# Kernel optimization log

Hardware: AMD Instinct MI355X
Metric: run time of the kernel (lower is better)

## Reference

```python
"""Hybrid parallel-head-group backbone layer for a flow-matching generator over latent tokens.

Inputs:  x (BATCH, SEQ, D_MODEL) noisy latent tokens (raster order of a (ROWS, GRID_W) grid),
         c (BATCH, D_MODEL) conditioning vector, ctx (BATCH, CTX_LEN, D_MODEL) context tokens,
         c_ctx (D_MODEL,) learned modulation vector for context tokens, plus per-layer weights.
Output:  (BATCH, SEQ, D_MODEL) latent stream after DEPTH layers and a final RMSNorm.

Each layer: adaLN-modulated RMSNorm -> one combined input projection whose columns are split into
(a) a Fourier head group (FNet: Re of 2-D DFT over positions x head channels, then per-head linear) and
(b) a bidirectional S5 head group (complex diagonal SSM, ZOH, associative scan, D skip, GELU-GLU);
concatenated -> one output projection -> gated residual; then adaLN RMSNorm -> SwiGLU -> gated residual.
Context tokens are an un-noised prefix through the same weights, modulated by c_ctx; they only read
context; the latent S5 scans start from the final context states of their own direction.
"""
import math
import jax, jax.numpy as jnp
from jax import lax

D_MODEL = 4096
BATCH = 2
SEQ = 8192
DEPTH = 1

CTX_LEN = 256
GRID_W = 64
MIX_W = D_MODEL
FOURIER_HEADS = 4
FOURIER_W = MIX_W // 2
FOURIER_HEAD_DIM = FOURIER_W // FOURIER_HEADS
S5_W = MIX_W - FOURIER_W
S5_GROUP = 16
S5_GROUPS = S5_W // S5_GROUP
S5_STATE = 64
FFN_HIDDEN = -(-8 * D_MODEL // (3 * 256)) * 256
N_MOD = 6
EPS = 1e-6
DT_MIN = 1e-3
DT_MAX = 1e-1


def rms_norm(x, g):
    xf = x.astype(jnp.float32)
    y = xf * lax.rsqrt(jnp.mean(xf * xf, axis=-1, keepdims=True) + EPS)
    return (y * g.astype(jnp.float32)).astype(x.dtype)


def modulate(h, shift, scale):
    return h * (1 + scale) + shift


def fourier_mixer(u, w_f):
    bsz, length, _ = u.shape
    uh = u.reshape(bsz, length, FOURIER_HEADS, FOURIER_HEAD_DIM).astype(jnp.float32)
    f = jnp.fft.fftn(uh, axes=(1, 3), norm="ortho").real.astype(u.dtype)
    y = jnp.einsum('blhd,hde->blhe', f, w_f)
    return y.reshape(bsz, length, FOURIER_W)


def _ssm_combine(e1, e2):
    a1, b1 = e1
    a2, b2 = e2
    return a1 * a2, a2 * b1 + b2


def s5_scan(u, h0, lam_re, lam_im, log_dt, b_re, b_im, c_re, c_im):
    """One-direction S5 scan. u: (B, L, G, S5_GROUP) float32 in scan order; h0: (B, G, P) complex64.
    Returns Re(C h_t): (B, L, G, S5_GROUP) float32 and the final state (B, G, P)."""
    f32 = jnp.float32
    dt = jnp.exp(log_dt.astype(f32))[:, None]
    lam = lax.complex(jnp.minimum(lam_re.astype(f32), -1e-4), lam_im.astype(f32))
    lam_dt = lam * dt
    lam_bar = jnp.exp(lam_dt)
    b_bar = ((lam_bar - 1) / lam)[..., None] * lax.complex(b_re.astype(f32), b_im.astype(f32))
    c_mat = lax.complex(c_re.astype(f32), c_im.astype(f32))
    steps = jnp.arange(1, GRID_W + 1, dtype=f32)[:, None, None]
    carry_decay = jnp.exp(lam_dt[None] * steps)
    bsz, length, n_groups, group_w = u.shape
    rows = length // GRID_W
    u_rows = jnp.moveaxis(u.reshape(bsz, rows, GRID_W, n_groups, group_w), 1, 0)

    def row_step(h, u_r):
        bu = jnp.einsum('gph,bwgh->bwgp', b_bar, u_r.astype(jnp.complex64))
        a = jnp.broadcast_to(lam_bar, bu.shape)
        _, hs = lax.associative_scan(_ssm_combine, (a, bu), axis=1)
        hs = hs + carry_decay[None] * h[:, None]
        y = jnp.einsum('ghp,bwgp->bwgh', c_mat, hs).real
        return hs[:, -1], y

    h_last, ys = lax.scan(row_step, h0, u_rows)
    return jnp.moveaxis(ys, 0, 1).reshape(bsz, length, n_groups, group_w), h_last


def s5_bidir(u, h0_f, h0_b, lam_re, lam_im, log_dt, b_re, b_im, c_re, c_im, d_skip):
    bsz, length, _ = u.shape
    uf = u.astype(jnp.float32)
    ug = uf.reshape(bsz, length, S5_GROUPS, S5_GROUP)
    y_f, h_f = s5_scan(ug, h0_f, lam_re[0], lam_im[0], log_dt[0], b_re[0], b_im[0], c_re[0], c_im[0])
    y_b, h_b = s5_scan(jnp.flip(ug, 1), h0_b, lam_re[1], lam_im[1], log_dt[1], b_re[1], b_im[1], c_re[1], c_im[1])
    y = (y_f + jnp.flip(y_b, 1)).reshape(bsz, length, S5_W) + d_skip.astype(jnp.float32) * uf
    return y.astype(u.dtype), h_f, h_b


def s5_glu(y, w_a, b_a, w_b, b_b):
    g = jax.nn.gelu(y)
    return (g @ w_a + b_a) * jax.nn.sigmoid(g @ w_b + b_b)


def swiglu(h, w_gate, w_up, w_down):
    return (jax.nn.silu(h @ w_gate) * (h @ w_up)) @ w_down


def setup_inputs(seed: int = 0) -> dict:
    key = jax.random.key(seed)
    ks = jax.random.split(key, 32)
    f32 = jnp.float32
    nrm = lambda k, s, std: jax.random.normal(k, s, f32) * std
    G, P, H = S5_GROUPS, S5_STATE, S5_GROUP
    ada_std = 0.5 * D_MODEL ** -0.5
    lam_im = math.pi * jnp.arange(P, dtype=f32)[None, None, None, :] + nrm(ks[10], (DEPTH, 2, G, P), 0.01)
    return {
        "x": nrm(ks[0], (BATCH, SEQ, D_MODEL), 1.0),
        "c": nrm(ks[1], (BATCH, D_MODEL), 1.0),
        "ctx": nrm(ks[2], (BATCH, CTX_LEN, D_MODEL), 1.0),
        "c_ctx": nrm(ks[3], (D_MODEL,), 1.0),
        "ada_w": nrm(ks[4], (DEPTH, D_MODEL, N_MOD * D_MODEL), ada_std),
        "ada_b": nrm(ks[5], (DEPTH, N_MOD * D_MODEL), 0.01),
        "norm1_g": 1.0 + nrm(ks[6], (DEPTH, D_MODEL), 0.01),
        "norm2_g": 1.0 + nrm(ks[7], (DEPTH, D_MODEL), 0.01),
        "w_in": nrm(ks[8], (DEPTH, D_MODEL, MIX_W), D_MODEL ** -0.5),
        "w_out": nrm(ks[9], (DEPTH, MIX_W, D_MODEL), MIX_W ** -0.5),
        "fourier_w": nrm(ks[11], (DEPTH, FOURIER_HEADS, FOURIER_HEAD_DIM, FOURIER_HEAD_DIM), FOURIER_HEAD_DIM ** -0.5),
        "s5_lam_re": -0.5 + nrm(ks[12], (DEPTH, 2, G, P), 0.01),
        "s5_lam_im": lam_im,
        "s5_log_dt": jax.random.uniform(ks[13], (DEPTH, 2, G), f32, math.log(DT_MIN), math.log(DT_MAX)),
        "s5_b_re": nrm(ks[14], (DEPTH, 2, G, P, H), (2.0 * H) ** -0.5),
        "s5_b_im": nrm(ks[15], (DEPTH, 2, G, P, H), (2.0 * H) ** -0.5),
        "s5_c_re": nrm(ks[16], (DEPTH, 2, G, H, P), (2.0 * P) ** -0.5),
        "s5_c_im": nrm(ks[17], (DEPTH, 2, G, H, P), (2.0 * P) ** -0.5),
        "s5_d": nrm(ks[18], (DEPTH, S5_W), 1.0),
        "glu_w_a": nrm(ks[19], (DEPTH, S5_W, S5_W), S5_W ** -0.5),
        "glu_b_a": nrm(ks[20], (DEPTH, S5_W), 0.01),
        "glu_w_b": nrm(ks[21], (DEPTH, S5_W, S5_W), S5_W ** -0.5),
        "glu_b_b": nrm(ks[22], (DEPTH, S5_W), 0.01),
        "ffn_w_gate": nrm(ks[23], (DEPTH, D_MODEL, FFN_HIDDEN), D_MODEL ** -0.5),
        "ffn_w_up": nrm(ks[24], (DEPTH, D_MODEL, FFN_HIDDEN), D_MODEL ** -0.5),
        "ffn_w_down": nrm(ks[25], (DEPTH, FFN_HIDDEN, D_MODEL), FFN_HIDDEN ** -0.5),
        "final_g": 1.0 + nrm(ks[26], (D_MODEL,), 0.01),
    }


def reference(x, c, ctx, c_ctx, ada_w, ada_b, norm1_g, norm2_g, w_in, w_out, fourier_w,
              s5_lam_re, s5_lam_im, s5_log_dt, s5_b_re, s5_b_im, s5_c_re, s5_c_im, s5_d,
              glu_w_a, glu_b_a, glu_w_b, glu_b_b, ffn_w_gate, ffn_w_up, ffn_w_down, final_g):
    bsz = x.shape[0]
    h_zero = jnp.zeros((bsz, S5_GROUPS, S5_STATE), jnp.complex64)
    for layer in range(DEPTH):
        last = layer == DEPTH - 1
        s5_p = (s5_lam_re[layer], s5_lam_im[layer], s5_log_dt[layer], s5_b_re[layer], s5_b_im[layer],
                s5_c_re[layer], s5_c_im[layer], s5_d[layer])
        glu_p = (glu_w_a[layer], glu_b_a[layer], glu_w_b[layer], glu_b_b[layer])
        ffn_p = (ffn_w_gate[layer], ffn_w_up[layer], ffn_w_down[layer])
        mod = (jax.nn.silu(c) @ ada_w[layer] + ada_b[layer]).reshape(bsz, 1, N_MOD, D_MODEL)
        mod_c = (jax.nn.silu(c_ctx) @ ada_w[layer] + ada_b[layer]).reshape(1, 1, N_MOD, D_MODEL)
        sh1, sc1, g1, sh2, sc2, g2 = (mod[:, :, i] for i in range(N_MOD))
        csh1, csc1, cg1, csh2, csc2, cg2 = (mod_c[:, :, i] for i in range(N_MOD))

        hc = modulate(rms_norm(ctx, norm1_g[layer]), csh1, csc1)
        yc_s, hf_ctx, hb_ctx = s5_bidir(hc @ w_in[layer][:, FOURIER_W:], h_zero, h_zero, *s5_p)

        h = modulate(rms_norm(x, norm1_g[layer]), sh1, sc1)
        z = h @ w_in[layer]
        y_four = fourier_mixer(z[..., :FOURIER_W], fourier_w[layer])
        y_s, _, _ = s5_bidir(z[..., FOURIER_W:], hf_ctx, hb_ctx, *s5_p)
        y_s = s5_glu(y_s, *glu_p)
        x = x + g1 * (jnp.concatenate([y_four, y_s], axis=-1) @ w_out[layer])
        x = x + g2 * swiglu(modulate(rms_norm(x, norm2_g[layer]), sh2, sc2), *ffn_p)

        if not last:
            yc_four = fourier_mixer(hc @ w_in[layer][:, :FOURIER_W], fourier_w[layer])
            yc = jnp.concatenate([yc_four, s5_glu(yc_s, *glu_p)], axis=-1) @ w_out[layer]
            ctx = ctx + cg1 * yc
            ctx = ctx + cg2 * swiglu(modulate(rms_norm(ctx, norm2_g[layer]), csh2, csc2), *ffn_p)
    return rms_norm(x, final_g)
```

## Files before the change

kernel.hip:

```cpp
#include <hip/hip_runtime.h>
#include <cstdio>
#include <cstdint>
#include <cmath>

#define LAS __attribute__((address_space(3)))
#define GAS __attribute__((address_space(1)))
#define HD __host__ __device__ __forceinline__
typedef unsigned short bf16;
typedef short bf16x8 __attribute__((ext_vector_type(8)));
typedef float f32x4 __attribute__((ext_vector_type(4)));
typedef float f32x2 __attribute__((ext_vector_type(2)));
typedef unsigned u32x4 __attribute__((ext_vector_type(4)));
typedef unsigned u32x2 __attribute__((ext_vector_type(2)));

constexpr int DM = 4096, NB = 2, SEQ = 8192, CTXL = 256, FFN = 11008;
constexpr int MTOK = NB * SEQ;
constexpr int MCTX = NB * CTXL;
constexpr int FW = 2048, FH = 4, FHD = 512;
constexpr int SG = 128, SH = 16, SP = 64;
constexpr int CH = 16, NCH = SEQ / CH;
constexpr int LS = 128, LF = 64;
constexpr float EPS = 1e-6f;

#ifndef MK_PER_PHASE
// ... 411 lines not shown
}
__device__ __forceinline__ void xcd_barrier_complete(unsigned* bar, unsigned x, unsigned& nloc, unsigned& nx) {
    const unsigned G = gridDim.x * gridDim.y * gridDim.z;
    unsigned sum, cnt, mine, sp = 0u;
    for (;;) {
        sum = 0u; cnt = 0u; mine = 0u;
#pragma unroll
        for (unsigned j = 0; j < 16; ++j) { const unsigned c = xb_ld(&bar[XB_XCNT(j)]); sum += c; cnt += (c > 0u) ? 1u : 0u; mine = (j == x) ? c : mine; }
        if (sum == G) break;
        __builtin_amdgcn_s_sleep(1);
        if ((++sp & 255u) == 0u) { if (xb_ld(&bar[XB_TMO])) break; if (sp > XB_SPIN_CAP) { atomicAdd(&bar[XB_TMO], 1u); break; } }
    }
    nloc = mine > 0u ? mine : 1u; nx = cnt > 0u ? cnt : 1u;
}
__device__ __forceinline__ void xcd_barrier(const XcdBarrier& b) {
    asm volatile("s_waitcnt vmcnt(0)" ::: "memory");
    __syncthreads();
    if (threadIdx.x == 0) {
        unsigned* bar = b.bar;
        __builtin_amdgcn_s_waitcnt(0);
        unsigned nloc = b.st[0], nx = b.st[1];
        if (nloc == 0u) { xcd_barrier_complete(bar, b.x, nloc, nx); b.st[0] = nloc; b.st[1] = nx; }
        const unsigned old = xb_add(&bar[XB_XSUB(b.x)], 1u);
        const unsigned gen = old / nloc;
        if (old + 1u == (gen + 1u) * nloc) {
            __builtin_amdgcn_fence(__ATOMIC_RELEASE, "agent");
            asm volatile("s_waitcnt vmcnt(0)" ::: "memory");
            const unsigned og = xb_add(&bar[XB_TOP], 1u);
            const unsigned tg = og / nx;
            if (og + 1u == (tg + 1u) * nx) xb_add(&bar[XB_TOPGEN], 1u);
            else XB_SPIN(xb_ld(&bar[XB_TOPGEN]) == tg, bar);
            __builtin_amdgcn_fence(__ATOMIC_ACQUIRE, "agent");
            xb_add(&bar[XB_XGEN(b.x)], 1u);
            asm volatile("s_waitcnt vmcnt(0)" ::: "memory");
        } else {
            XB_SPIN(xb_ld(&bar[XB_XGEN(b.x)]) == gen, bar);
            __builtin_amdgcn_fence(__ATOMIC_ACQUIRE, "agent");
            asm volatile("s_waitcnt vmcnt(0)" ::: "memory");
        }
    }
    __syncthreads();
}

struct Args { const float* in[27]; float* out; unsigned char* ws; int ph_lo, ph_hi; };
struct Frame { LAS unsigned char* lds; volatile LAS unsigned* MISC; gu32* ctl; int tid, lane, wave, vcu, G; };
__device__ __forceinline__ float wave_sum(float v) {
#pragma unroll
    for (int o = 1; o < 64; o <<= 1) v += __shfl_xor(v, o);
    return v;
}

__device__ __forceinline__ void transpose_item64(const float* W, int K, int N, bf16* WT, int k0, int n0, int drow0, LAS bf16* T, int lane) {
    const int r4 = lane >> 4, cg = lane & 15;
    f32x4 v[16];
    const float* wp = W + (size_t)(k0 + 8 * r4) * N + n0 + 4 * cg;
#pragma unroll
    for (int i = 0; i < 16; ++i) v[i] = *(const GAS f32x4*)(wp + (size_t)(32 * (i >> 3) + (i & 7)) * N);
#pragma unroll
    for (int q = 0; q < 2; ++q)
#pragma unroll
        for (int j = 0; j < 4; ++j) {
            u32x4 w; w.x = gg::cvt_pk_bf16(v[8 * q + 0][j], v[8 * q + 1][j]); w.y = gg::cvt_pk_bf16(v[8 * q + 2][j], v[8 * q + 3][j]);
            w.z = gg::cvt_pk_bf16(v[8 * q + 4][j], v[8 * q + 5][j]); w.w = gg::cvt_pk_bf16(v[8 * q + 6][j], v[8 * q + 7][j]);
            *(LAS u32x4*)(T + (4 * cg + j) * 72 + 32 * q + 8 * r4) = w;
        }
    LDS_WAIT(); asm volatile("" ::: "memory");
    const int kc = lane & 7, nl = lane >> 3;
#pragma unroll
    for (int ps = 0; ps < 8; ++ps) { const int n = 8 * ps + nl; const u32x4 w = *(const LAS u32x4*)(T + n * 72 + 8 * kc);
        *(GAS u32x4*)(WT + (size_t)(drow0 + n) * K + k0 + 8 * kc) = w; }
    LDS_WAIT(); asm volatile("" ::: "memory");
}
template <bool ILV>
__device__ __forceinline__ void transpose_matrix(const Frame& F, const float* W, int K, int N, bf16* WT, int ilv_half, int& item_base, int gw, int NGW) {
    LAS bf16* T = (LAS bf16*)(F.lds + RING_OFF + F.wave * 16384);
    const int nblk = N / 64, nitems = (K / 64) * nblk;
    const int first = (gw - (item_base % NGW) + NGW) % NGW;
    for (int it = first; it < nitems; it += NGW) {
        const int kb = it / nblk, nb = it % nblk, k0 = 64 * kb, n0 = 64 * nb;
        const int drow0 = ILV ? (256 * (n0 >> 7) + 128 * ilv_half + (n0 & 127)) : n0;
        transpose_item64(W, K, N, WT, k0, n0, drow0, T, F.lane);
    }
    item_base += nitems;
}

__device__ __forceinline__ void ada_phase(const Frame& F, const float* c, const float* cctx, const float* ada_w, const float* ada_b, float* mod) {
    LAS float* sv = (LAS float*)(F.lds + RING_OFF);
    LAS float* red = (LAS float*)(F.lds + RING_OFF + 49152);
    for (int i = F.tid; i < 3 * DM; i += NWAVES * 64) { const int v = i / DM, k = i % DM; const float x = v < 2 ? c[v * DM + k] : cctx[k]; sv[i] = silu_f(x); }
    __syncthreads();
    const int NCOL = 6 * DM;
    for (int blk = F.vcu; blk < NCOL / 96; blk += F.G) {
        const int n0 = blk * 96;
        const int cg = F.tid % 24, rs = F.tid / 24;
        f32x4 a0 = {0.f, 0.f, 0.f, 0.f}, a1 = a0, a2 = a0;
        if (rs < 21) {
            const float* wp = ada_w + n0 + 4 * cg;
#pragma unroll 8
            for (int k = rs; k < DM; k += 21) {
                const f32x4 w = *(const f32x4*)(wp + (size_t)k * NCOL);
                a0 += w * sv[k]; a1 += w * sv[DM + k]; a2 += w * sv[2 * DM + k];
            }
            LAS float* r = red + (rs * 3) * 96 + 4 * cg;
            *(LAS f32x4*)(r) = a0; *(LAS f32x4*)(r + 96) = a1; *(LAS f32x4*)(r + 192) = a2;
        }
        __syncthreads();
        if (F.tid < 288) {
            const int v = F.tid / 96, n = F.tid % 96; float s = 0.f;
            for (int r = 0; r < 21; ++r) s += red[(r * 3 + v) * 96 + n];
            mod[(size_t)v * NCOL + n0 + n] = s + ada_b[n0 + n];
        }
        __syncthreads();
    }
}

__device__ __forceinline__ void norm_mod_row(const float* xrow, const float* g, const float* sh, const float* sc, bf16* orow, int lane, bf16* xcopy = nullptr) {
    const GAS f32x4* xr = (const GAS f32x4*)xrow + lane;
    f32x4 v[16]; float s = 0.f;
#pragma unroll
    for (int j = 0; j < 16; ++j) { v[j] = xr[64 * j]; s += (v[j].x * v[j].x + v[j].y * v[j].y) + (v[j].z * v[j].z + v[j].w * v[j].w); }
    if (xcopy) { GAS u32x2* c8 = (GAS u32x2*)xcopy + lane;
#pragma unroll
        for (int j = 0; j < 16; ++j) { u32x2 w; w.x = gg::cvt_pk_bf16(v[j].x, v[j].y); w.y = gg::cvt_pk_bf16(v[j].z, v[j].w); c8[64 * j] = w; } }
    const float rstd = 1.f / sqrtf(wave_sum(s) * (1.f / DM) + EPS);
    GAS u32x2* o8 = (GAS u32x2*)orow + lane;
#pragma unroll
    for (int j = 0; j < 16; ++j) {
        const int col = 4 * (lane + 64 * j);
        const f32x4 gg_ = *(const f32x4*)(g + col), shv = *(const f32x4*)(sh + col), scv = *(const f32x4*)(sc + col);
        const f32x4 y = (v[j] * rstd) * gg_ * (scv + 1.f) + shv;
        u32x2 w; w.x = pk2(y.x, y.y); w.y = pk2(y.z, y.w); o8[64 * j] = w;
    }
}
__device__ __forceinline__ void norm_mod_row_b(const bf16* xrow, const float* g, const float* sh, const float* sc, bf16* orow, int lane) {
    const GAS u32x4* xr = (const GAS u32x4*)xrow + lane;
    f32x4 v[8][2]; float s = 0.f;
#pragma unroll
    for (int j = 0; j < 8; ++j) { const u32x4 w = xr[64 * j]; v[j][0] = bf4lo(w); v[j][1] = bf4hi(w);
#pragma unroll
        for (int t = 0; t < 2; ++t) s += (v[j][t].x * v[j][t].x + v[j][t].y * v[j][t].y) + (v[j][t].z * v[j][t].z + v[j][t].w * v[j][t].w); }
    const float rstd = 1.f / sqrtf(wave_sum(s) * (1.f / DM) + EPS);
    GAS u32x4* o = (GAS u32x4*)orow + lane;
#pragma unroll
    for (int j = 0; j < 8; ++j) { const int col = 8 * (lane + 64 * j); f32x4 y[2];
#pragma unroll
        for (int t = 0; t < 2; ++t) { const f32x4 gg_ = *(const f32x4*)(g + col + 4 * t), shv = *(const f32x4*)(sh + col + 4 * t), scv = *(const f32x4*)(sc + col + 4 * t); y[t] = (v[j][t] * rstd) * gg_ * (scv + 1.f) + shv; }
        o[64 * j] = gg::pack8(y[0], y[1]); }
}
__device__ __forceinline__ void stage_mod_lds(const Frame& F, LAS float* P, const float* g, const float* sh, const float* sc, int set) {
    for (int i = F.tid * 4; i < DM; i += NWAVES * 64 * 4) {
        const f32x4 gv = *(const f32x4*)(g + i), sv = *(const f32x4*)(sc + i), hv = *(const f32x4*)(sh + i);
        *(LAS f32x4*)(P + set * 2 * DM + i) = gv * (sv + 1.f); *(LAS f32x4*)(P + set * 2 * DM + DM + i) = hv; }
}
__device__ __forceinline__ void norm_mod_row_lds(const float* xrow, const LAS float* gm, const LAS float* shl, bf16* orow, int lane, bf16* xcopy) {
    const GAS f32x4* xr = (const GAS f32x4*)xrow + lane;
    f32x4 v[16]; float s = 0.f;
#pragma unroll
    for (int j = 0; j < 16; ++j) { v[j] = xr[64 * j]; s += (v[j].x * v[j].x + v[j].y * v[j].y) + (v[j].z * v[j].z + v[j].w * v[j].w); }
    if (xcopy) { GAS u32x2* c8 = (GAS u32x2*)xcopy + lane;
#pragma unroll
        for (int j = 0; j < 16; ++j) { u32x2 w; w.x = gg::cvt_pk_bf16(v[j].x, v[j].y); w.y = gg::cvt_pk_bf16(v[j].z, v[j].w); c8[64 * j] = w; } }
    const float rstd = 1.f / sqrtf(wave_sum(s) * (1.f / DM) + EPS);
    GAS u32x2* o8 = (GAS u32x2*)orow + lane;
#pragma unroll
    for (int j = 0; j < 16; ++j) { const int col = 4 * (lane + 64 * j);
        const f32x4 y = (v[j] * rstd) * *(const LAS f32x4*)(gm + col) + *(const LAS f32x4*)(shl + col);
        u32x2 w; w.x = gg::cvt_pk_bf16(y.x, y.y); w.y = gg::cvt_pk_bf16(y.z, y.w); o8[64 * j] = w; }
}
__device__ __forceinline__ void norm_mod_row_b_lds(const bf16* xrow, const LAS float* gm, const LAS float* shl, bf16* orow, int lane) {
    const GAS u32x4* xr = (const GAS u32x4*)xrow + lane;
    u32x4 w[8]; float s = 0.f;
#pragma unroll
    for (int j = 0; j < 8; ++j) { w[j] = xr[64 * j]; const f32x4 a = bf4lo(w[j]), b = bf4hi(w[j]); s += (a.x * a.x + a.y * a.y) + (a.z * a.z + a.w * a.w) + (b.x * b.x + b.y * b.y) + (b.z * b.z + b.w * b.w); }
    const float rstd = 1.f / sqrtf(wave_sum(s) * (1.f / DM) + EPS);
    GAS u32x4* o = (GAS u32x4*)orow + lane;
#pragma unroll
    for (int j = 0; j < 8; ++j) { const int col = 8 * (lane + 64 * j);
        const f32x4 y0 = (bf4lo(w[j]) * rstd) * *(const LAS f32x4*)(gm + col) + *(const LAS f32x4*)(shl + col), y1 = (bf4hi(w[j]) * rstd) * *(const LAS f32x4*)(gm + col + 4) + *(const LAS f32x4*)(shl + col + 4);
        o[64 * j] = gg::pack8(y0, y1); }
}
__device__ __forceinline__ void norm_row_b2f_load(const bf16* xrow, int lane, u32x2 (&w)[16]) {
    const GAS u32x2* xr = (const GAS u32x2*)xrow + lane;
#pragma unroll
    for (int j = 0; j < 16; ++j) w[j] = xr[64 * j];
}
__device__ __forceinline__ void norm_row_b2f_finish(const u32x2 (&w)[16], const LAS float* gl, float* orow, int lane) {
    float s = 0.f;
#pragma unroll
    for (int j = 0; j < 16; ++j) { const float a0 = __builtin_bit_cast(float, w[j].x << 16), a1 = __builtin_bit_cast(float, w[j].x & 0xffff0000u), a2 = __builtin_bit_cast(float, w[j].y << 16), a3 = __builtin_bit_cast(float, w[j].y & 0xffff0000u);
        s += (a0 * a0 + a1 * a1) + (a2 * a2 + a3 * a3); }
    const float rstd = 1.f / sqrtf(wave_sum(s) * (1.f / DM) + EPS);
#pragma unroll
    for (int j = 0; j < 16; ++j) { const int col = 4 * lane + 256 * j;
        f32x4 v; v.x = __builtin_bit_cast(float, w[j].x << 16); v.y = __builtin_bit_cast(float, w[j].x & 0xffff0000u); v.z = __builtin_bit_cast(float, w[j].y << 16); v.w = __builtin_bit_cast(float, w[j].y & 0xffff0000u);
        *(GAS f32x4*)(orow + col) = (v * rstd) * *(const LAS f32x4*)(gl + col); }
}
__device__ __forceinline__ void norm_row_b2f(const bf16* xrow, const float* g, float* orow, int lane) {
    const GAS u32x4* xr = (const GAS u32x4*)xrow + lane;
    f32x4 v[8][2]; float s = 0.f;
#pragma unroll
    for (int j = 0; j < 8; ++j) { const u32x4 w = xr[64 * j]; v[j][0] = bf4lo(w); v[j][1] = bf4hi(w);
#pragma unroll
        for (int t = 0; t < 2; ++t) s += (v[j][t].x * v[j][t].x + v[j][t].y * v[j][t].y) + (v[j][t].z * v[j][t].z + v[j][t].w * v[j][t].w); }
    const float rstd = 1.f / sqrtf(wave_sum(s) * (1.f / DM) + EPS);
#pragma unroll
    for (int j = 0; j < 8; ++j) { const int col = 8 * (lane + 64 * j);
#pragma unroll
        for (int t = 0; t < 2; ++t) *(GAS f32x4*)(orow + col + 4 * t) = (v[j][t] * rstd) * *(const f32x4*)(g + col + 4 * t); }
}
__device__ __forceinline__ void norm_row_f32(const float* xrow, const float* g, float* orow, int lane) {
    const GAS f32x4* xr = (const GAS f32x4*)xrow + lane;
    f32x4 v[16]; float s = 0.f;
#pragma unroll
    for (int j = 0; j < 16; ++j) { v[j] = xr[64 * j]; s += (v[j].x * v[j].x + v[j].y * v[j].y) + (v[j].z * v[j].z + v[j].w * v[j].w); }
    const float rstd = 1.f / sqrtf(wave_sum(s) * (1.f / DM) + EPS);
    GAS f32x4* o = (GAS f32x4*)orow + lane;
#pragma unroll
    for (int j = 0; j < 16; ++j) { const int col = 4 * (lane + 64 * j); o[64 * j] = (v[j] * rstd) * *(const f32x4*)(g + col); }
}

__device__ __forceinline__ void dft_tables(const Frame& F, bf16* F1, bf16* F2, float* TW) {
    const int gt = F.vcu * (NWAVES * 64) + F.tid, NT = F.G * NWAVES * 64;
    for (int i = gt; i < 256 * 256; i += NT) {
        const int row = i >> 8, col = i & 255, rp = row >> 7, k1 = row & 127, ri = col >> 7, ls = col & 127;
        float s, c; sincos_rev((float)((k1 * ls) & 127) * (1.f / 128.f), s, c);
        const float v = (rp == ri) ? c : (rp == 0 ? s : -s);
        F1[i] = (bf16)f2bf(v);
    }
    for (int i = gt; i < 256 * 512; i += NT) {
        const int row = i >> 9, col = i & 511, j = row >> 6, k2 = row & 63, jp = col >> 7, ri = (col >> 6) & 1, lf = col & 63;
        float s, c; sincos_rev((float)((k2 * lf) & 63) * (1.f / 64.f), s, c);
        F2[i] = (bf16)f2bf(j == jp ? (ri == 0 ? c : s) : 0.f);
    }
    for (int i = gt; i < 8192; i += NT) { float s, c; sincos_rev((float)i * (1.f / 8192.f), s, c); TW[2 * i] = c; TW[2 * i + 1] = -s; }
}
__device__ __forceinline__ void wcs_phase(const Frame& F, const float* fw, bf16* Wcs) {
    LAS float* cs = (LAS float*)(F.lds + RING_OFF);
    for (int i = F.tid; i < 512; i += NWAVES * 64) { float s, c; sincos_rev((float)i * (1.f / 512.f), s, c); cs[2 * i] = c; cs[2 * i + 1] = s; }
    __syncthreads();
    const int gw = F.vcu * NWAVES + F.wave, NGW = F.G * NWAVES;
    for (int it = gw; it < FH * 8 * 64; it += NGW) {
        const int h = it >> 9, db = (it >> 6) & 7, eb = it & 63, d = db * 64 + F.lane, e0 = eb * 8;
        float ac[8], as[8];
#pragma unroll
        for (int j = 0; j < 8; ++j) { ac[j] = 0.f; as[j] = 0.f; }
        const float* wp = fw + (size_t)h * FHD * FHD + e0;
#pragma unroll 2
        for (int m = 0; m < FHD; ++m) {
            const int idx = (m * d) & 511; const float c = cs[2 * idx], s = cs[2 * idx + 1];
            const f32x4 w0 = *(const f32x4*)(wp + (size_t)m * FHD), w1 = *(const f32x4*)(wp + (size_t)m * FHD + 4);
#pragma unroll
            for (int j = 0; j < 4; ++j) { ac[j] += c * w0[j]; as[j] += s * w0[j]; ac[4 + j] += c * w1[j]; as[4 + j] += s * w1[j]; }
        }
        bf16* o = Wcs + (size_t)h * 1024 * FHD + d;
#pragma unroll
        for (int j = 0; j < 8; ++j) { o[(size_t)(e0 + j) * FHD] = (bf16)f2bf(ac[j] * (1.f / 2048.f)); o[(size_t)(512 + e0 + j) * FHD] = (bf16)f2bf(-as[j] * (1.f / 2048.f)); }
    }
}
__device__ __forceinline__ void s5_matrices(const Frame& F, const float* const* in, bf16* SBm, bf16* KCm);

enum { IN_X = 0, IN_C, IN_CTX, IN_CCTX, IN_ADAW, IN_ADAB, IN_N1G, IN_N2G, IN_WIN, IN_WOUT, IN_FW, IN_LRE, IN_LIM, IN_LDT, IN_BRE, IN_BIM, IN_CRE, IN_CIM, IN_SD,
       IN_GWA, IN_GBA, IN_GWB, IN_GBB, IN_WG, IN_WU, IN_WD, IN_FG };

template <class P2, class PF> struct S5TabT { P2 LP, Bb, Cc; PF Kt, dsk; };
template <class P2> HD cpx ldc(P2 p, int i) { const f32x2 v = p[i]; return cpx{v.x, v.y}; }
template <class TT> HD float sb_entry(const TT& T, int row, int col) {
    const int dir = row >> 7, p = (row >> 1) & 63, ri = row & 1, j = col >> 4, hi = col & 15, e = dir == 0 ? 15 - j : j;
    const cpx t = cmul(ldc(T.LP, (dir * 17 + e) * 64 + p), ldc(T.Bb, (dir * 64 + p) * 16 + hi)); return ri == 0 ? t.r : t.i;
}
template <class TT> HD float kc_entry(const TT& T, int row, int col) {
    const int jo = row >> 4, ho = row & 15;
    if (col < 256) { const int i = col >> 4, hi = col & 15;
        if (i < jo) return T.Kt[((0 * 16 + (jo - i)) * 16 + ho) * 16 + hi];
        if (i > jo) return T.Kt[((1 * 16 + (i - jo)) * 16 + ho) * 16 + hi];
        return T.Kt[((0 * 16 + 0) * 16 + ho) * 16 + hi] + T.Kt[((1 * 16 + 0) * 16 + ho) * 16 + hi] + (ho == hi ? T.dsk[ho] : 0.f); }
    const int cc = col - 256, dir = cc >> 7, p = (cc >> 1) & 63, ri = cc & 1, e = dir == 0 ? jo + 1 : 16 - jo;
    const cpx t = cmul(ldc(T.Cc, (dir * 16 + ho) * 64 + p), ldc(T.LP, (dir * 17 + e) * 64 + p)); return ri == 0 ? t.r : -t.i;
}

__device__ __forceinline__ void s5_matrices(const Frame& F, const float* const* in, bf16* SBm, bf16* KCm) {
    LAS f32x2* LP = (LAS f32x2*)(F.lds + RING_OFF);
    LAS f32x2* Bb = (LAS f32x2*)(F.lds + RING_OFF + 17408);
    LAS f32x2* Cc = (LAS f32x2*)(F.lds + RING_OFF + 33792);
    LAS float* Kt = (LAS float*)(F.lds + RING_OFF + 50176);
    LAS float* dsk = (LAS float*)(F.lds + RING_OFF + 82944);
    for (int it = F.vcu; it < SG * 2; it += F.G) {
        const int g = it >> 1, half = it & 1;
        __syncthreads();
        if (F.tid < 128) { const int dir = F.tid >> 6, p = F.tid & 63; const S5P q = s5_param(in[IN_LRE], in[IN_LIM], in[IN_LDT], dir, g, p);
            for (int n = 0; n <= 16; ++n) { const cpx v = s5_pow(q, (float)n); LP[(dir * 17 + n) * 64 + p] = (f32x2){v.r, v.i}; } }
        if (F.tid >= 128 && F.tid < 144) dsk[F.tid - 128] = in[IN_SD][g * 16 + (F.tid - 128)];
        for (int i = F.tid; i < 2 * 64 * 16; i += NWAVES * 64) { const int dir = i >> 10, p = (i >> 4) & 63, h = i & 15;
            const S5P q = s5_param(in[IN_LRE], in[IN_LIM], in[IN_LDT], dir, g, p); const cpx cf = s5_coef(q);
            const size_t bi = (((size_t)dir * SG + g) * SP + p) * SH + h; const cpx v = cmul(cf, cpx{in[IN_BRE][bi], in[IN_BIM][bi]}); Bb[i] = (f32x2){v.r, v.i};
            const int ho = (i >> 6) & 15, pp = i & 63; const size_t ci = (((size_t)dir * SG + g) * SH + ho) * SP + pp; Cc[i] = (f32x2){in[IN_CRE][ci], in[IN_CIM][ci]}; }
        __syncthreads();
        {
            const int dir = F.tid >> 8, tau = (F.tid >> 4) & 15, ho = F.tid & 15; float a[16];
#pragma unroll
            for (int h = 0; h < 16; ++h) a[h] = 0.f;
            for (int p = 0; p < 64; ++p) { const f32x2 c = Cc[(dir * 16 + ho) * 64 + p], l = LP[(dir * 17 + tau) * 64 + p]; const cpx t = cpx{c.x * l.x - c.y * l.y, c.x * l.y + c.y * l.x};
#pragma unroll
                for (int h = 0; h < 16; ++h) { const f32x2 b = Bb[(dir * 64 + p) * 16 + h]; a[h] += t.r * b.x - t.i * b.y; } }
#pragma unroll
            for (int h = 0; h < 16; ++h) Kt[((dir * 16 + tau) * 16 + ho) * 16 + h] = a[h];
        }
        __syncthreads();
        const S5TabT<const LAS f32x2*, const LAS float*> T{LP, Bb, Cc, Kt, dsk};
        bf16* sb = SBm + (size_t)g * 256 * 256 + (size_t)half * 128 * 256; bf16* kc = KCm + (size_t)g * 256 * 512 + (size_t)half * 128 * 512;
        for (int ck = F.tid; ck < 128 * 256 / 8; ck += NWAVES * 64) { const int row = half * 128 + (ck >> 5), c0 = (ck & 31) * 8; u32x4 w;
            w.x = pk2(sb_entry(T, row, c0), sb_entry(T, row, c0 + 1)); w.y = pk2(sb_entry(T, row, c0 + 2), sb_entry(T, row, c0 + 3));
            w.z = pk2(sb_entry(T, row, c0 + 4), sb_entry(T, row, c0 + 5)); w.w = pk2(sb_entry(T, row, c0 + 6), sb_entry(T, row, c0 + 7));
            *(u32x4*)(sb + (size_t)(ck >> 5) * 256 + c0) = w; }
        for (int ck = F.tid; ck < 128 * 512 / 8; ck += NWAVES * 64) { const int row = half * 128 + (ck >> 6), c0 = (ck & 63) * 8; u32x4 w;
            w.x = pk2(kc_entry(T, row, c0), kc_entry(T, row, c0 + 1)); w.y = pk2(kc_entry(T, row, c0 + 2), kc_entry(T, row, c0 + 3));
            w.z = pk2(kc_entry(T, row, c0 + 4), kc_entry(T, row, c0 + 5)); w.w = pk2(kc_entry(T, row, c0 + 6), kc_entry(T, row, c0 + 7));
            *(u32x4*)(kc + (size_t)(ck >> 6) * 512 + c0) = w; }
    }
    __syncthreads();
}

__device__ __forceinline__ void ctx_gemm(const Frame& F, const bf16* HnCtx, const bf16* WinS5, float* Zc) {
    LAS float* part = (LAS float*)(F.lds + RING_OFF);
    const int fr = F.lane & 15, fq = F.lane >> 4;
    for (int t = F.vcu; t < (MCTX / 64) * (2048 / 64); t += F.G) {
        const int mt = t >> 5, ntile = t & 31;
        f32x4 acc[4][4];
#pragma unroll
        for (int a = 0; a < 4; ++a)
#pragma unroll
            for (int b = 0; b < 4; ++b) acc[a][b] = (f32x4){0.f, 0.f, 0.f, 0.f};
        const bf16* ap = HnCtx + (size_t)(mt * 64 + fr) * DM + F.wave * 64 + fq * 16;
        const bf16* bp = WinS5 + (size_t)(ntile * 64 + fr) * DM + F.wave * 64 + fq * 16;
#define CTX_LD(af_, bf_, k_) do { _Pragma("unroll") for (int kk = 0; kk < 2; ++kk) _Pragma("unroll") for (int a = 0; a < 4; ++a) { \
            af_[kk][a] = *(const bf16x8*)(ap + (size_t)a * 16 * DM + ((k_) >> 1) * 512 + kk * 8); bf_[kk][a] = *(const bf16x8*)(bp + (size_t)a * 16 * DM + ((k_) >> 1) * 512 + kk * 8); } } while (0)
#define CTX_MM(af_, bf_) do { _Pragma("unroll") for (int kk = 0; kk < 2; ++kk) _Pragma("unroll") for (int a = 0; a < 4; ++a) _Pragma("unroll") for (int b = 0; b < 4; ++b) \
            acc[a][b] = __builtin_amdgcn_mfma_f32_16x16x32_bf16(bf_[kk][b], af_[kk][a], acc[a][b], 0, 0, 0); } while (0)
        {
            bf16x8 af0[2][4], bf0[2][4], af1[2][4], bf1[2][4];
            CTX_LD(af0, bf0, 0);
#pragma unroll
            for (int k = 0; k < 16; k += 4) {
                CTX_LD(af1, bf1, k + 2);
                CTX_MM(af0, bf0);
                if (k + 4 < 16) CTX_LD(af0, bf0, k + 4);
                CTX_MM(af1, bf1);
            }
        }
#undef CTX_LD
#undef CTX_MM
        __syncthreads();
#pragma unroll
        for (int a = 0; a < 4; ++a)
#pragma unroll
            for (int b = 0; b < 4; ++b) *(LAS f32x4*)(part + ((size_t)F.wave * 64 + a * 16 + fr) * 64 + ((b * 16 + 4 * fq) ^ (fr * 4))) = acc[a][b];
        __syncthreads();
        for (int i = F.tid; i < 64 * 64 / 4; i += NWAVES * 64) { const int r = i >> 4, c4 = (i & 15) * 4, sw = r * 64 + (c4 ^ ((r & 15) * 4));
            f32x4 s = *(LAS f32x4*)(part + sw);
#pragma unroll
            for (int w = 1; w < 8; ++w) s += *(LAS f32x4*)(part + (size_t)w * 4096 + sw); *(f32x4*)(Zc + (size_t)(mt * 64 + r) * 2048 + ntile * 64 + c4) = s; }
        __syncthreads();
    }
}

__device__ __forceinline__ void carry_phase(const Frame& F, const float* const* in, const float* Zc, const bf16* Sst, bf16* UH, const bf16* SBm) {
    LAS float* uc = (LAS float*)(F.lds + RING_OFF);
    LAS bf16* Sbuf = (LAS bf16*)(F.lds + RING_OFF + 32768);
    LAS bf16* Hbuf = (LAS bf16*)(F.lds + RING_OFF + 65536);
    LAS float* Scx = (LAS float*)(F.lds + RING_OFF + 65536);
    for (int bg = F.vcu; bg < NB * SG; bg += F.G) {
        const int b = bg / SG, g = bg % SG;
        __syncthreads();
        const int fr = F.lane & 15, fq = F.lane >> 4;
        bf16x8 sbf[2][8];
        { const bf16* sp = SBm + (size_t)g * 65536 + (size_t)(F.wave * 32 + fr) * 256 + fq * 8;
#pragma unroll
          for (int nb = 0; nb < 2; ++nb)
#pragma unroll
              for (int s = 0; s < 8; ++s) sbf[nb][s] = *(const bf16x8*)(sp + nb * 16 * 256 + s * 32); }
        { const int s = F.tid >> 1, hf = F.tid & 1; const float* zp = Zc + (size_t)(b * CTXL + s) * 2048 + g * 16 + hf * 8; LAS float* up = uc + (s >> 4) * 260 + (s & 15) * 16 + hf * 8;
          *(LAS f32x4*)up = *(const f32x4*)zp; *(LAS f32x4*)(up + 4) = *(const f32x4*)(zp + 4); }
        __syncthreads();
        {
            f32x4 acc[2] = {(f32x4){0.f, 0.f, 0.f, 0.f}, (f32x4){0.f, 0.f, 0.f, 0.f}};
#pragma unroll
            for (int s = 0; s < 8; ++s) {
                const f32x4 u0 = *(LAS f32x4*)(uc + fr * 260 + s * 32 + fq * 8), u1 = *(LAS f32x4*)(uc + fr * 260 + s * 32 + fq * 8 + 4);
                const bf16x8 af = __builtin_bit_cast(bf16x8, gg::pack8(u0, u1));
#pragma unroll
                for (int nb = 0; nb < 2; ++nb) acc[nb] = __builtin_amdgcn_mfma_f32_16x16x32_bf16(sbf[nb][s], af, acc[nb], 0, 0, 0);
            }
#pragma unroll
            for (int nb = 0; nb < 2; ++nb) *(LAS f32x4*)(Scx + fr * 260 + F.wave * 32 + nb * 16 + 4 * fq) = acc[nb];
        }
        __syncthreads();
        const int dir = F.wave & 1, seg = F.wave >> 1, p = F.lane;
        const S5P q = s5_param(in[IN_LRE], in[IN_LIM], in[IN_LDT], dir, g, p);
        cpx H{0.f, 0.f}; const cpx l16 = s5_pow(q, 16.f);
        if (seg == 0) {
#pragma unroll
            for (int cc = 0; cc < 16; ++cc) { const int c = dir == 0 ? cc : 15 - cc; const f32x2 sv = *(LAS f32x2*)(Scx + c * 260 + dir * 128 + 2 * p);
                H = cpx{__builtin_fmaf(l16.r, H.r, __builtin_fmaf(-l16.i, H.i, sv.x)), __builtin_fmaf(l16.r, H.i, __builtin_fmaf(l16.i, H.r, sv.y))}; }
        }
        const bf16* sbase = Sst + ((size_t)g * 1024 + (size_t)b * NCH) * 256;
        bf16* hbase = UH + ((size_t)g * 1024 + (size_t)b * NCH) * 512 + 256;
#define CARRY_SRC(pc_, i_) (sbase + (size_t)((((F.tid + (i_) * 512) >> 10) == 0) ? 64 * (pc_) + (((F.tid + (i_) * 512) >> 4) & 63) : NCH - 1 - 64 * (pc_) - (((F.tid + (i_) * 512) >> 4) & 63)) * 256 + ((F.tid + (i_) * 512) >> 10) * 128 + ((F.tid + (i_) * 512) & 15) * 8)
        u32x4 pre[4];
#pragma unroll
        for (int i = 0; i < 4; ++i) pre[i] = *(const u32x4*)CARRY_SRC(0, i);
        for (int pc = 0; pc < 8; ++pc) {
// ... 41 lines not shown
    F.ctl = (gu32*)(ws + WS_CTL);
    for (int u = F.tid; u < (LDS_BYTES - LDSCTL_OFF) / 4; u += NWAVES * 64) ((LAS unsigned*)(F.lds + LDSCTL_OFF))[u] = 0u;
    __syncthreads();
    XcdBarrier bar; bar.bar = (unsigned*)(F.ctl + CW_BAR); bar.x = 0; bar.st = nullptr;
    if (!MK_PER_PHASE) bar = xcd_barrier_post((unsigned*)(F.ctl + CW_BAR), F.MISC + 8);
#define GRID_BAR() do { if (MK_PER_PHASE) { if (F.tid == 0) __hip_atomic_store(F.ctl + CW_TMO, 0xBADBA0u, RLX_AGENT); } else { xcd_barrier(bar); } } while (0)
    const int lo = args.ph_lo, hi = args.ph_hi;
#ifndef MK_PHASE_MASK
#define MK_PHASE_MASK 0xFFFF
#endif
#define IN(k) (((MK_PHASE_MASK >> (k)) & 1) && lo <= (k) && (k) < hi)
#define BOTH(k) (IN(k) && IN((k) + 1))
#ifndef MK_DUP
#define MK_DUP (-1)
#endif
#define REP(k) _Pragma("unroll") for (int rep_ = 0; rep_ < ((MK_DUP == (k)) ? 2 : 1); ++rep_)

    float* mod = (float*)(ws + WS_MOD);
    bf16* Win_t = (bf16*)(ws + WS_WIN); bf16* Wout_t = (bf16*)(ws + WS_WOUT); bf16* Wglu_t = (bf16*)(ws + WS_WGLU);
    bf16* Wgu_t = (bf16*)(ws + WS_WGU); bf16* Wdn_t = (bf16*)(ws + WS_WDN);
    bf16* Hn = (bf16*)(ws + WS_HN); bf16* Hid = (bf16*)(ws + WS_HID); bf16* CAT = (bf16*)(ws + WS_CAT); bf16* Gb = (bf16*)(ws + WS_G);
    bf16* ZF = (bf16*)(ws + WS_ZF); bf16* UH = (bf16*)(ws + WS_UH); bf16* Sst = (bf16*)(ws + WS_SST);
    float* Zc = (float*)(ws + WS_ZC); bf16* XR = (bf16*)(ws + WS_XR);
    const float* x = args.in[IN_X];
    float* out = args.out;
    const int gw = F.vcu * NWAVES + F.wave, NGW = F.G * NWAVES;

    if (IN(0)) { REP(0) {
#define P0_MEM() do { int ib = 0; \
        transpose_matrix<false>(F, args.in[IN_WIN], DM, DM, Win_t, 0, ib, gw, NGW); \
        transpose_matrix<false>(F, args.in[IN_WOUT], DM, DM, Wout_t, 0, ib, gw, NGW); \
        transpose_matrix<true>(F, args.in[IN_GWA], 2048, 2048, Wglu_t, 0, ib, gw, NGW); \
        transpose_matrix<true>(F, args.in[IN_GWB], 2048, 2048, Wglu_t, 1, ib, gw, NGW); \
        transpose_matrix<true>(F, args.in[IN_WG], DM, FFN, Wgu_t, 0, ib, gw, NGW); \
        transpose_matrix<true>(F, args.in[IN_WU], DM, FFN, Wgu_t, 1, ib, gw, NGW);         \
        __syncthreads(); \
        ada_phase(F, args.in[IN_C], args.in[IN_CCTX], args.in[IN_ADAW], args.in[IN_ADAB], mod); } while (0)
#define P0_CMP() do { dft_tables(F, (bf16*)(ws + WS_F1), (bf16*)(ws + WS_F2), (float*)(ws + WS_TW)); \
        wcs_phase(F, args.in[IN_FW], (bf16*)(ws + WS_WCS)); \
        s5_matrices(F, args.in, (bf16*)(ws + WS_SB), (bf16*)(ws + WS_KC)); } while (0)
        if (F.vcu & 1) { P0_MEM(); __syncthreads(); P0_CMP(); } else { P0_CMP(); __syncthreads(); P0_MEM(); }
#undef P0_MEM
#undef P0_CMP
        }
        if (BOTH(0)) GRID_BAR();
    }
    if (IN(1)) { REP(1) {
        { LAS float* P = (LAS float*)(F.lds + RING_OFF);
          __syncthreads();
          stage_mod_lds(F, P, args.in[IN_N1G], mod, mod + DM, 0); stage_mod_lds(F, P, args.in[IN_N1G], mod + (size_t)6 * DM, mod + (size_t)6 * DM + DM, 1);
          stage_mod_lds(F, P, args.in[IN_N1G], mod + (size_t)12 * DM, mod + (size_t)12 * DM + DM, 2);
          __syncthreads();
          for (int m = gw; m < MTOK + MCTX; m += NGW) {
              if (m < MTOK) { const int b = m / SEQ; norm_mod_row_lds(x + (size_t)m * DM, P + b * 2 * DM, P + b * 2 * DM + DM, Hn + (size_t)m * DM, F.lane, XR + (size_t)m * DM); }
              else norm_mod_row_lds(args.in[IN_CTX] + (size_t)(m - MTOK) * DM, P + 2 * 2 * DM, P + 2 * 2 * DM + DM, Hn + (size_t)m * DM, F.lane, nullptr);
          }
          __syncthreads(); }
        }
        if (BOTH(1)) GRID_BAR();
    }
    if (IN(2)) { REP(2) {
        gg::Gemm g{(const char*)Hn, (const char*)Win_t, DM * 2, DM * 2, DM / 64};
        gg::Order2D S; S.init(MTOK / 256, DM / 256, F.G, (int)blockIdx.x, g.lda, g.ldb);
        Epi1<EpiZ> E{EpiZ{ZF, UH}};
        gg::gemm_phase<Epi1<EpiZ>, gg::Order2D, true>(F.lds + RING_OFF, g, S, E);
        REP(21) ctx_gemm(F, Hn + (size_t)MTOK * DM, Win_t + (size_t)FW * DM, Zc);
        }
        if (BOTH(2)) GRID_BAR();
    }
    if (IN(3)) { {
        REP(30) { const gg::Gemm g = gemm_S(ws); gg::OrderS5 S{F.G, (int)blockIdx.x, (size_t)256 * 256 * 2}; Epi1<EpiS> E{EpiS{Sst}};
          gg::gemm_phase<Epi1<EpiS>, gg::OrderS5, true>(F.lds + RING_OFF, g, S, E); }
#if MK_FOURIER
        REP(31) { const gg::Gemm g = gemm_F1(ws); gg::OrderF1 S{F.G, (int)blockIdx.x}; Epi1<EpiF1> E{EpiF1{(bf16*)(ws + WS_X1)}};
          gg::gemm_phase<Epi1<EpiF1>, gg::OrderF1, true>(F.lds + RING_OFF, g, S, E); }
#endif
        }
        if (BOTH(3)) GRID_BAR();
    }
    if (IN(4)) { {
        REP(40) carry_phase(F, args.in, Zc, Sst, UH, (const bf16*)(ws + WS_SB));
#if MK_FOURIER
        REP(41) { const gg::Gemm g = gemm_F2(ws); gg::OrderLin S{1024, F.G, (int)blockIdx.x, (size_t)256 * 512}; EpiPairA<EpiF2> E{EpiF2{(bf16*)(ws + WS_X2), (const float*)(ws + WS_TW)}};
          gg::gemm_phase<EpiPairA<EpiF2>, gg::OrderLin, true>(F.lds + RING_OFF, g, S, E); }
#endif
        }
        if (BOTH(4)) GRID_BAR();
    }
    if (IN(5)) { {
        REP(50) { const gg::Gemm g = gemm_Y(ws); gg::OrderS5 S{F.G, (int)blockIdx.x, (size_t)256 * 512 * 2}; Epi1<EpiY> E{EpiY{Gb}};
          gg::gemm_phase<Epi1<EpiY>, gg::OrderS5, true>(F.lds + RING_OFF, g, S, E); }
#if MK_FOURIER
        REP(51) { const gg::Gemm g = gemm_F3(ws); gg::OrderLin S{512, F.G, (int)blockIdx.x, (size_t)256 * 1024}; Epi1<EpiF3> E{EpiF3{CAT}};
          gg::gemm_phase<Epi1<EpiF3>, gg::OrderLin, true, true>(F.lds + RING_OFF, g, S, E); }
#endif
        }
        if (BOTH(5)) GRID_BAR();
    }
    if (IN(6)) { REP(6) {
        gg::Gemm g = gemm_GLU(ws);
        gg::Order2D S; S.init(MTOK / 256, 4096 / 256, F.G, (int)blockIdx.x, g.lda, g.ldb);
        EpiGluDrv E{EpiGLU{CAT, args.in[IN_GBA], args.in[IN_GBB]}};
        gg::gemm_phase<EpiGluDrv, gg::Order2D, true>(F.lds + RING_OFF, g, S, E);
        }
        if (BOTH(6)) GRID_BAR();
    }
    if (IN(7)) { REP(7) {
#if MK_FOURIER
        gg::Gemm g{(const char*)CAT, (const char*)Wout_t, DM * 2, DM * 2, DM / 64};
#else
        gg::Gemm g{(const char*)(CAT + FW), (const char*)(Wout_t + FW), DM * 2, DM * 2, FW / 64};
#endif
        gg::Order2D S; S.init(MTOK / 256, DM / 256, F.G, (int)blockIdx.x, g.lda, g.ldb);
        EpiResidB E{XR, mod + 2 * DM, 6 * DM};
        gg::gemm_phase<EpiResidB, gg::Order2D, true>(F.lds + RING_OFF, g, S, E);
        }
        if (BOTH(7)) GRID_BAR();
    }
    if (IN(8)) { REP(8) {
        { LAS float* P = (LAS float*)(F.lds + RING_OFF);
          __syncthreads();
          stage_mod_lds(F, P, args.in[IN_N2G], mod + 3 * DM, mod + 4 * DM, 0); stage_mod_lds(F, P, args.in[IN_N2G], mod + (size_t)6 * DM + 3 * DM, mod + (size_t)6 * DM + 4 * DM, 1);
          __syncthreads();
          for (int m = gw; m < MTOK; m += NGW) { const int b = m / SEQ; norm_mod_row_b_lds(XR + (size_t)m * DM, P + b * 2 * DM, P + b * 2 * DM + DM, Hn + (size_t)m * DM, F.lane); }
          __syncthreads(); }
        }
        if (BOTH(8)) GRID_BAR();
    }
    if (IN(9)) { REP(9) {
        gg::Gemm g{(const char*)Hn, (const char*)Wgu_t, DM * 2, DM * 2, DM / 64};
        gg::Order2D S; S.init(MTOK / 256, 2 * FFN / 256, F.G, (int)blockIdx.x, g.lda, g.ldb);
        EpiPairB<EpiSwiGLU> E{EpiSwiGLU{Hid}};
        gg::gemm_phase<EpiPairB<EpiSwiGLU>, gg::Order2D, true>(F.lds + RING_OFF, g, S, E);
        {
            const int rem = S.nwg % F.G, c = (int)blockIdx.x;
            if (rem == 0 || c >= rem) { int ib2 = 0; transpose_matrix<false>(F, args.in[IN_WD], FFN, DM, Wdn_t, 0, ib2, ((rem == 0 ? c : c - rem) * NWAVES + F.wave), (rem == 0 ? F.G : F.G - rem) * NWAVES); }
        }
        }
        if (BOTH(9)) GRID_BAR();
    }
    if (IN(10)) {
        gg::Gemm g{(const char*)Hid, (const char*)Wdn_t, FFN * 2, FFN * 2, FFN / 64};
        gg::Order2D S; S.init(MTOK / 256, DM / 256, F.G, (int)blockIdx.x, g.lda, g.ldb);
        EpiResidB E{XR, mod + 5 * DM, 6 * DM};
        gg::gemm_phase<EpiResidB, gg::Order2D, true>(F.lds + RING_OFF, g, S, E);
        if (BOTH(10)) GRID_BAR();
    }
    if (IN(11)) {
        const bool poison = (__hip_atomic_load(F.ctl + CW_TMO, RLX_AGENT) != 0u) || (__hip_atomic_load((gu32*)((unsigned*)(F.ctl + CW_BAR) + XB_TMO), RLX_AGENT) != 0u);
        LAS float* gl = (LAS float*)(F.lds + RING_OFF);
        __syncthreads();
        for (int i = F.tid * 4; i < DM; i += NWAVES * 64 * 4) *(LAS f32x4*)(gl + i) = *(const f32x4*)(args.in[IN_FG] + i);
        __syncthreads();
        u32x2 wc_[16], wn_[16];
        if (gw < MTOK) norm_row_b2f_load(XR + (size_t)gw * DM, F.lane, wc_);
        for (int m = gw; m < MTOK; m += NGW) {
            const bool more = m + NGW < MTOK;
            if (more) norm_row_b2f_load(XR + (size_t)(m + NGW) * DM, F.lane, wn_);
            norm_row_b2f_finish(wc_, gl, out + (size_t)m * DM, F.lane);
            if (poison && F.lane == 0) out[(size_t)m * DM] = __builtin_nanf("");
            if (more) {
#pragma unroll
                for (int j = 0; j < 16; ++j) wc_[j] = wn_[j];
            }
        }
    }
#undef IN
#undef BOTH
}

extern "C" void kernel_launch(void* const* d_in, const int* in_sizes, int n_in, void* d_out, int out_size, void* d_ws, size_t ws_size, hipStream_t stream) {
    static int grid = 0;
    if (grid == 0) {
        if (n_in != 27 || out_size != MTOK * DM || ws_size < WS_END) { fprintf(stderr, "kernel_launch: unexpected shapes (n_in %d out %d ws %zu need %zu)\n", n_in, out_size, ws_size, (size_t)WS_END); grid = -1; return; }
        int dev = 0, cus = 0, per_cu = 0;
        if (hipGetDevice(&dev) != hipSuccess || hipDeviceGetAttribute(&cus, hipDeviceAttributeMultiprocessorCount, dev) != hipSuccess) { grid = -1; return; }
        if (hipFuncSetAttribute((const void*)mk_fwd, hipFuncAttributeMaxDynamicSharedMemorySize, LDS_BYTES) != hipSuccess) { fprintf(stderr, "kernel_launch: hipFuncSetAttribute failed\n"); grid = -1; return; }
        if (hipOccupancyMaxActiveBlocksPerMultiprocessor(&per_cu, (const void*)mk_fwd, NWAVES * 64, LDS_BYTES) != hipSuccess || per_cu < 1)
            fprintf(stderr, "kernel_launch: occupancy query reports %d\n", per_cu);
        (void)hipGetLastError();
        grid = cus;
    }
    if (grid < 0) return;
    (void)in_sizes;
    if (hipMemsetAsync((char*)d_ws + WS_CTL, 0, CTL_ZERO_BYTES, stream) != hipSuccess) return;
    Args a{};
    for (int i = 0; i < 27; ++i) a.in[i] = (const float*)d_in[i];
    a.out = (float*)d_out; a.ws = (unsigned char*)d_ws;
#if MK_PER_PHASE
    for (int p = 0; p < NPHASE; ++p) { a.ph_lo = p; a.ph_hi = p + 1; hipLaunchKernelGGL(mk_fwd, dim3(grid), dim3(NWAVES * 64), LDS_BYTES, stream, a); }
#else
    a.ph_lo = 0; a.ph_hi = NPHASE;
    hipLaunchKernelGGL(mk_fwd, dim3(grid), dim3(NWAVES * 64), LDS_BYTES, stream, a);
#endif
}
```

Before: 5.266 ms.

## Widen norm-mod stores via DPP pair merge, stage Fourier weights in LDS, drop final-norm prefetch

In the modulated RMSNorm row routine, adjacent lanes exchange packed bf16 halves through DPP so each lane writes one 16-byte store instead of two 8-byte ones. The wcs weight-precompute phase now stages 256-row slabs of the Fourier head weights into LDS, shared by all waves in a block, and uses packed cos/sin f32x2 accumulation instead of per-wave global loads. The final-norm loop drops its software prefetch of the next row in favour of a simpler single-row load, trading latency hiding for fewer live registers. These are unrelated local changes, and the added block barriers in wcs_phase assume every wave in a block runs the same number of iterations.

```diff
diff --git a/kernel.hip b/kernel.hip
--- a/kernel.hip
+++ b/kernel.hip
@@ -587,20 +587,28 @@
         const f32x4 gv = *(const f32x4*)(g + i), sv = *(const f32x4*)(sc + i), hv = *(const f32x4*)(sh + i);
         *(LAS f32x4*)(P + set * 2 * DM + i) = gv * (sv + 1.f); *(LAS f32x4*)(P + set * 2 * DM + DM + i) = hv; }
 }
+__device__ __forceinline__ u32x4 pair_merge(const u32x2 aj, const u32x2 aj1, bool even) {
+    const u32x2 snd = even ? aj1 : aj; u32x2 rcv;
+    rcv.x = (unsigned)__builtin_amdgcn_update_dpp(0, (int)snd.x, 0xB1, 0xf, 0xf, false); rcv.y = (unsigned)__builtin_amdgcn_update_dpp(0, (int)snd.y, 0xB1, 0xf, 0xf, false);
+    u32x4 o; if (even) { o.x = aj.x; o.y = aj.y; o.z = rcv.x; o.w = rcv.y; } else { o.x = rcv.x; o.y = rcv.y; o.z = aj1.x; o.w = aj1.y; } return o;
+}
 __device__ __forceinline__ void norm_mod_row_lds(const float* xrow, const LAS float* gm, const LAS float* shl, bf16* orow, int lane, bf16* xcopy) {
     const GAS f32x4* xr = (const GAS f32x4*)xrow + lane;
     f32x4 v[16]; float s = 0.f;
 #pragma unroll
     for (int j = 0; j < 16; ++j) { v[j] = xr[64 * j]; s += (v[j].x * v[j].x + v[j].y * v[j].y) + (v[j].z * v[j].z + v[j].w * v[j].w); }
-    if (xcopy) { GAS u32x2* c8 = (GAS u32x2*)xcopy + lane;
-#pragma unroll
-        for (int j = 0; j < 16; ++j) { u32x2 w; w.x = gg::cvt_pk_bf16(v[j].x, v[j].y); w.y = gg::cvt_pk_bf16(v[j].z, v[j].w); c8[64 * j] = w; } }
+    const bool even = (lane & 1) == 0;
+    const int ocol = even ? 4 * lane : 4 * (lane - 1) + 256;
+    if (xcopy) {
+#pragma unroll
+        for (int j = 0; j < 16; j += 2) { u32x2 a, b; a.x = gg::cvt_pk_bf16(v[j].x, v[j].y); a.y = gg::cvt_pk_bf16(v[j].z, v[j].w); b.x = gg::cvt_pk_bf16(v[j + 1].x, v[j + 1].y); b.y = gg::cvt_pk_bf16(v[j + 1].z, v[j + 1].w);
+            *(GAS u32x4*)(xcopy + ocol + 256 * j) = pair_merge(a, b, even); } }
     const float rstd = 1.f / sqrtf(wave_sum(s) * (1.f / DM) + EPS);
-    GAS u32x2* o8 = (GAS u32x2*)orow + lane;
-#pragma unroll
-    for (int j = 0; j < 16; ++j) { const int col = 4 * (lane + 64 * j);
-        const f32x4 y = (v[j] * rstd) * *(const LAS f32x4*)(gm + col) + *(const LAS f32x4*)(shl + col);
-        u32x2 w; w.x = gg::cvt_pk_bf16(y.x, y.y); w.y = gg::cvt_pk_bf16(y.z, y.w); o8[64 * j] = w; }
+#pragma unroll
+    for (int j = 0; j < 16; j += 2) { u32x2 a, b;
+        { const int col = 4 * (lane + 64 * j); const f32x4 y = (v[j] * rstd) * *(const LAS f32x4*)(gm + col) + *(const LAS f32x4*)(shl + col); a.x = gg::cvt_pk_bf16(y.x, y.y); a.y = gg::cvt_pk_bf16(y.z, y.w); }
+        { const int col = 4 * (lane + 64 * (j + 1)); const f32x4 y = (v[j + 1] * rstd) * *(const LAS f32x4*)(gm + col) + *(const LAS f32x4*)(shl + col); b.x = gg::cvt_pk_bf16(y.x, y.y); b.y = gg::cvt_pk_bf16(y.z, y.w); }
+        *(GAS u32x4*)(orow + ocol + 256 * j) = pair_merge(a, b, even); }
 }
 __device__ __forceinline__ void norm_mod_row_b_lds(const bf16* xrow, const LAS float* gm, const LAS float* shl, bf16* orow, int lane) {
     const GAS u32x4* xr = (const GAS u32x4*)xrow + lane;
@@ -614,15 +622,11 @@
         const f32x4 y0 = (bf4lo(w[j]) * rstd) * *(const LAS f32x4*)(gm + col) + *(const LAS f32x4*)(shl + col), y1 = (bf4hi(w[j]) * rstd) * *(const LAS f32x4*)(gm + col + 4) + *(const LAS f32x4*)(shl + col + 4);
         o[64 * j] = gg::pack8(y0, y1); }
 }
-__device__ __forceinline__ void norm_row_b2f_load(const bf16* xrow, int lane, u32x2 (&w)[16]) {
+__device__ __forceinline__ void norm_row_b2f_lds(const bf16* xrow, const LAS float* gl, float* orow, int lane) {
     const GAS u32x2* xr = (const GAS u32x2*)xrow + lane;
-#pragma unroll
-    for (int j = 0; j < 16; ++j) w[j] = xr[64 * j];
-}
-__device__ __forceinline__ void norm_row_b2f_finish(const u32x2 (&w)[16], const LAS float* gl, float* orow, int lane) {
-    float s = 0.f;
-#pragma unroll
-    for (int j = 0; j < 16; ++j) { const float a0 = __builtin_bit_cast(float, w[j].x << 16), a1 = __builtin_bit_cast(float, w[j].x & 0xffff0000u), a2 = __builtin_bit_cast(float, w[j].y << 16), a3 = __builtin_bit_cast(float, w[j].y & 0xffff0000u);
+    u32x2 w[16]; float s = 0.f;
+#pragma unroll
+    for (int j = 0; j < 16; ++j) { w[j] = xr[64 * j]; const float a0 = __builtin_bit_cast(float, w[j].x << 16), a1 = __builtin_bit_cast(float, w[j].x & 0xffff0000u), a2 = __builtin_bit_cast(float, w[j].y << 16), a3 = __builtin_bit_cast(float, w[j].y & 0xffff0000u);
         s += (a0 * a0 + a1 * a1) + (a2 * a2 + a3 * a3); }
     const float rstd = 1.f / sqrtf(wave_sum(s) * (1.f / DM) + EPS);
 #pragma unroll
@@ -671,26 +675,35 @@
 }
 __device__ __forceinline__ void wcs_phase(const Frame& F, const float* fw, bf16* Wcs) {
     LAS float* cs = (LAS float*)(F.lds + RING_OFF);
+    LAS float* Wl = (LAS float*)(F.lds + RING_OFF + 4096);
     for (int i = F.tid; i < 512; i += NWAVES * 64) { float s, c; sincos_rev((float)i * (1.f / 512.f), s, c); cs[2 * i] = c; cs[2 * i + 1] = s; }
     __syncthreads();
-    const int gw = F.vcu * NWAVES + F.wave, NGW = F.G * NWAVES;
-    for (int it = gw; it < FH * 8 * 64; it += NGW) {
-        const int h = it >> 9, db = (it >> 6) & 7, eb = it & 63, d = db * 64 + F.lane, e0 = eb * 8;
-        float ac[8], as[8];
-#pragma unroll
-        for (int j = 0; j < 8; ++j) { ac[j] = 0.f; as[j] = 0.f; }
-        const float* wp = fw + (size_t)h * FHD * FHD + e0;
-#pragma unroll 2
-        for (int m = 0; m < FHD; ++m) {
-            const int idx = (m * d) & 511; const float c = cs[2 * idx], s = cs[2 * idx + 1];
-            const f32x4 w0 = *(const f32x4*)(wp + (size_t)m * FHD), w1 = *(const f32x4*)(wp + (size_t)m * FHD + 4);
-#pragma unroll
-            for (int j = 0; j < 4; ++j) { ac[j] += c * w0[j]; as[j] += s * w0[j]; ac[4 + j] += c * w1[j]; as[4 + j] += s * w1[j]; }
-        }
+    for (int it0 = F.vcu * NWAVES; it0 < FH * 8 * 64; it0 += F.G * NWAVES) {
+        const int it = it0 + F.wave, h = it >> 9, db = (it >> 6) & 7, d = db * 64 + F.lane, ew0 = (it0 & 63) * 8;
+        f32x2 acc[8];
+#pragma unroll
+        for (int j = 0; j < 8; ++j) acc[j] = (f32x2){0.f, 0.f};
+        for (int mh = 0; mh < 2; ++mh) {
+            __syncthreads();
+            { const float* src = fw + (size_t)h * FHD * FHD + (size_t)(mh * 256) * FHD + ew0;
+#pragma unroll
+              for (int p = 0; p < 8; ++p) { const int idx = F.tid + p * 512, r = idx >> 4, c4 = (idx & 15) * 4; *(LAS f32x4*)(Wl + r * 64 + c4) = *(const f32x4*)(src + (size_t)r * FHD + c4); } }
+            __syncthreads();
+            const LAS float* wl = Wl + F.wave * 8;
+#pragma unroll 4
+            for (int mm = 0; mm < 256; ++mm) {
+                const int m = mh * 256 + mm, idx = (m * d) & 511; const f32x2 c2 = *(const LAS f32x2*)(cs + 2 * idx);
+                const f32x4 w0 = *(const LAS f32x4*)(wl + mm * 64), w1 = *(const LAS f32x4*)(wl + mm * 64 + 4);
+                acc[0] += c2 * (f32x2){w0.x, w0.x}; acc[1] += c2 * (f32x2){w0.y, w0.y}; acc[2] += c2 * (f32x2){w0.z, w0.z}; acc[3] += c2 * (f32x2){w0.w, w0.w};
+                acc[4] += c2 * (f32x2){w1.x, w1.x}; acc[5] += c2 * (f32x2){w1.y, w1.y}; acc[6] += c2 * (f32x2){w1.z, w1.z}; acc[7] += c2 * (f32x2){w1.w, w1.w};
+            }
+        }
+        const int e0 = (it & 63) * 8;
         bf16* o = Wcs + (size_t)h * 1024 * FHD + d;
 #pragma unroll
-        for (int j = 0; j < 8; ++j) { o[(size_t)(e0 + j) * FHD] = (bf16)f2bf(ac[j] * (1.f / 2048.f)); o[(size_t)(512 + e0 + j) * FHD] = (bf16)f2bf(-as[j] * (1.f / 2048.f)); }
-    }
+        for (int j = 0; j < 8; ++j) { o[(size_t)(e0 + j) * FHD] = (bf16)f2bf(acc[j].x * (1.f / 2048.f)); o[(size_t)(512 + e0 + j) * FHD] = (bf16)f2bf(-acc[j].y * (1.f / 2048.f)); }
+    }
+    __syncthreads();
 }
 __device__ __forceinline__ void s5_matrices(const Frame& F, const float* const* in, bf16* SBm, bf16* KCm);
 
@@ -1038,17 +1051,9 @@
         __syncthreads();
         for (int i = F.tid * 4; i < DM; i += NWAVES * 64 * 4) *(LAS f32x4*)(gl + i) = *(const f32x4*)(args.in[IN_FG] + i);
         __syncthreads();
-        u32x2 wc_[16], wn_[16];
-        if (gw < MTOK) norm_row_b2f_load(XR + (size_t)gw * DM, F.lane, wc_);
         for (int m = gw; m < MTOK; m += NGW) {
-            const bool more = m + NGW < MTOK;
-            if (more) norm_row_b2f_load(XR + (size_t)(m + NGW) * DM, F.lane, wn_);
-            norm_row_b2f_finish(wc_, gl, out + (size_t)m * DM, F.lane);
+            norm_row_b2f_lds(XR + (size_t)m * DM, gl, out + (size_t)m * DM, F.lane);
             if (poison && F.lane == 0) out[(size_t)m * DM] = __builtin_nanf("");
-            if (more) {
-#pragma unroll
-                for (int j = 0; j < 16; ++j) wc_[j] = wn_[j];
-            }
         }
     }
 #undef IN
```

Measured after the change: 5.207 ms, median of 2. No clear change (-1.1%).
